# Kernel tuning notes

Hardware: AMD Instinct MI355X
Metric: run time of the kernel (lower is better)

## Reference

```python
import math
import jax, jax.numpy as jnp
from jax import lax
import numpy as np

D_MODEL = 1024
BATCH = 16
SEQ = 256
DEPTH = 2
DEC_BATCH = 2
DEC_SEQ = 1024
PAST_LEN = 512

GRID_W = 64
HEAD_DIM = 64
MIX_A = D_MODEL // 2
MIX_B = D_MODEL // 4
MIX_C = D_MODEL - MIX_A - MIX_B
N_HEADS_A = MIX_A // (2 * HEAD_DIM)
KEY_DIM_B = HEAD_DIM
VAL_DIM_B = HEAD_DIM
N_HEADS_B = MIX_B // VAL_DIM_B
N_HEADS_C = MIX_C // HEAD_DIM
N_KV_C = N_HEADS_C // 2
GQA_GROUP = N_HEADS_C // N_KV_C
D_FF = 4 * D_MODEL
Q_BLOCK = 128
CHUNK = 64
ROPE_THETA = 10000.0
ROPE_AXIS_PAIRS = HEAD_DIM // 4
ALPHA = (2 * DEPTH) ** 0.25
BETA = (8 * DEPTH) ** -0.25
LN_EPS = 1e-6
RMS_EPS = 1e-6
F_MIN = 1e-6
PROJ_SIZES = (MIX_A, MIX_A, MIX_A,
              N_HEADS_B * KEY_DIM_B, N_HEADS_B * KEY_DIM_B,
              N_HEADS_B * KEY_DIM_B,
              N_HEADS_B * VAL_DIM_B, N_HEADS_B * VAL_DIM_B,
              MIX_C, N_KV_C * HEAD_DIM, N_KV_C * HEAD_DIM)
N_IN = sum(PROJ_SIZES)


def _layernorm(x, g, b):
    xf = x.astype(jnp.float32)
    mu = jnp.mean(xf, axis=-1, keepdims=True)
    var = jnp.mean(jnp.square(xf - mu), axis=-1, keepdims=True)
    return ((xf - mu) * lax.rsqrt(var + LN_EPS)).astype(x.dtype) * g + b


def _rmsnorm(x, g):
    xf = x.astype(jnp.float32)
    y = xf * lax.rsqrt(jnp.mean(jnp.square(xf), axis=-1, keepdims=True) + RMS_EPS)
    return y.astype(x.dtype) * g


def _axial_rope_tables(n_tokens):
    rows = n_tokens // GRID_W
    row = jnp.repeat(jnp.arange(rows, dtype=jnp.float32), GRID_W)
    col = (jnp.arange(rows * GRID_W) % GRID_W).astype(jnp.float32)
    inv = ROPE_THETA ** (-jnp.arange(ROPE_AXIS_PAIRS, dtype=jnp.float32) / ROPE_AXIS_PAIRS)
    ang = jnp.concatenate([row[:, None] * inv, col[:, None] * inv], axis=-1)
    return jnp.cos(ang), jnp.sin(ang)


def _apply_rope(x, cos, sin):
    shp = x.shape
    bshape = (1, cos.shape[0]) + (1,) * (x.ndim - 3) + (cos.shape[1],)
    c, s = cos.reshape(bshape), sin.reshape(bshape)
    xf = x.astype(jnp.float32).reshape(shp[:-1] + (HEAD_DIM // 2, 2))
    x1, x2 = xf[..., 0], xf[..., 1]
    out = jnp.stack([x1 * c - x2 * s, x1 * s + x2 * c], axis=-1)
    return out.reshape(shp).astype(x.dtype)


def _query_block_sweep(fn, q):
    B, T = q.shape[:2]
    nb = T // Q_BLOCK
    qb = jnp.moveaxis(q.reshape((B, nb, Q_BLOCK) + q.shape[2:]), 1, 0)
    out = jnp.moveaxis(lax.map(fn, qb), 0, 1)
    return out.reshape((B, T) + out.shape[3:])


def _diff_attn_block(qb, k, v, lam):
    s = jnp.einsum('bqhmd,bkhmd->bhmqk', qb, k).astype(jnp.float32) * HEAD_DIM ** -0.5
    p = jax.nn.softmax(s, axis=-1)
    w = p[:, :, 0] - lam * p[:, :, 1]
    return jnp.einsum('bhqk,bkhe->bqhe', w.astype(v.dtype), v)


def _gqa_block(qb, k, v):
    s = jnp.einsum('bqngd,bknd->bngqk', qb, k).astype(jnp.float32) * HEAD_DIM ** -0.5
    p = jax.nn.softmax(s, axis=-1).astype(v.dtype)
    return jnp.einsum('bngqk,bknd->bqngd', p, v)


def _log_forget(x, lb):
    lb = lb.astype(jnp.float32)
    f = lb + (1.0 - lb) * jax.nn.sigmoid(x.astype(jnp.float32))
    return jnp.log(jnp.maximum(f, F_MIN))


def _hgrn2_scan(q, k, v, g, s0):
    B, T, H, DK = q.shape
    DV = v.shape[-1]
    nc = T // CHUNK

    def chunks(a):
        a = a.astype(jnp.float32).reshape((B, nc, CHUNK) + a.shape[2:])
        return jnp.moveaxis(a, 1, 0)

    causal = jnp.tril(jnp.ones((CHUNK, CHUNK), dtype=bool))[None, :, :, None, None]

    def step(S, xs):
        qc, kc, vc, gc = xs
        b = jnp.cumsum(gc, axis=1)
        o_inter = jnp.einsum('bthk,bhkv->bthv', qc * jnp.exp(b), S)
        diff = b[:, :, None] - b[:, None, :]
        decay = jnp.where(causal, jnp.exp(jnp.where(causal, diff, 0.0)), 0.0)
        attn = jnp.einsum('bthk,bshk,btshk->bths', qc, kc, decay)
        o_intra = jnp.einsum('bths,bshv->bthv', attn, vc)
        b_end = b[:, -1]
        S = jnp.exp(b_end)[..., None] * S + jnp.einsum(
            'bshk,bshv->bhkv', kc * jnp.exp(b_end[:, None] - b), vc)
        return S, o_inter + o_intra

    s_fin, o = lax.scan(step, s0.astype(jnp.float32), (chunks(q), chunks(k), chunks(v), chunks(g)))
    return jnp.moveaxis(o, 0, 1).reshape(B, T, H, DV), s_fin


def _token_mixer(h, lp, li, rope, ctx):
    B, T, _ = h.shape
    z = h @ lp['w_in']
    qa, ka, va, qb, fb_f, fb_b, ib, gb, qc, kc, vc = jnp.split(
        z, np.cumsum(PROJ_SIZES)[:-1].tolist(), axis=-1)
    qa = qa.reshape(B, T, N_HEADS_A, 2, HEAD_DIM)
    ka = ka.reshape(B, T, N_HEADS_A, 2, HEAD_DIM)
    va = va.reshape(B, T, N_HEADS_A, 2 * HEAD_DIM)
    qc = _rmsnorm(qc.reshape(B, T, N_HEADS_C, HEAD_DIM), lp['qnorm_g'])
    kc = _rmsnorm(kc.reshape(B, T, N_KV_C, HEAD_DIM), lp['knorm_g'])
    vc = vc.reshape(B, T, N_KV_C, HEAD_DIM)
    if ctx is None:
        ka_all, va_all, kc_all, vc_all = ka, va, kc, vc
        s0_f = s0_b = jnp.zeros((B, N_HEADS_B, KEY_DIM_B, VAL_DIM_B), jnp.float32)
    else:
        cos, sin = rope
        qa = _apply_rope(qa, cos, sin)
        qc = _apply_rope(qc, cos, sin)
        ka_all = jnp.concatenate([_apply_rope(ka, cos, sin), ctx[0]], axis=1)
        va_all = jnp.concatenate([va, ctx[1]], axis=1)
        kc_all = jnp.concatenate([_apply_rope(kc, cos, sin), ctx[2]], axis=1)
        vc_all = jnp.concatenate([vc, ctx[3]], axis=1)
        s0_f, s0_b = ctx[4], ctx[5]

    lam_init = 0.8 - 0.6 * math.exp(-0.3 * li)
    lam = (jnp.exp(jnp.sum(lp['lam_q1'].astype(jnp.float32) * lp['lam_k1'].astype(jnp.float32)))
           - jnp.exp(jnp.sum(lp['lam_q2'].astype(jnp.float32) * lp['lam_k2'].astype(jnp.float32)))
           + lam_init)
    oa = _query_block_sweep(lambda q: _diff_attn_block(q, ka_all, va_all, lam), qa)
    oa = _rmsnorm(oa, lp['subln_g']) * (1.0 - lam_init)

    g_f = _log_forget(fb_f, lp['lb_fwd']).reshape(B, T, N_HEADS_B, KEY_DIM_B)
    g_b = _log_forget(fb_b, lp['lb_bwd']).reshape(B, T, N_HEADS_B, KEY_DIM_B)
    qb = jax.nn.silu(qb).reshape(B, T, N_HEADS_B, KEY_DIM_B)
    vb = ib.reshape(B, T, N_HEADS_B, VAL_DIM_B)
    flip = lambda a: jnp.flip(a, axis=1)
    o_f, s_f = _hgrn2_scan(qb, -jnp.expm1(g_f), vb, g_f, s0_f)
    o_b, s_b = _hgrn2_scan(flip(qb), -jnp.expm1(flip(g_b)), flip(vb), flip(g_b), s0_b)
    ob = (o_f + flip(o_b)).astype(h.dtype)
    ob = _rmsnorm(ob, lp['gnorm_g']) * jax.nn.silu(gb.reshape(B, T, N_HEADS_B, VAL_DIM_B))

    oc = _query_block_sweep(lambda q: _gqa_block(q, kc_all, vc_all),
                            qc.reshape(B, T, N_KV_C, GQA_GROUP, HEAD_DIM))

    mixed = jnp.concatenate([oa.reshape(B, T, MIX_A), ob.reshape(B, T, MIX_B),
                             oc.reshape(B, T, MIX_C)], axis=-1)
    own = (ka, va, kc, vc, s_f.astype(h.dtype), s_b.astype(h.dtype))
    return mixed @ lp['w_out'], own


def _layer(x, mod, lp, li, rope, ctx):
    sh1, sc1, g1, sh2, sc2, g2 = jnp.split(mod, 6, axis=-1)
    m, own = _token_mixer(x * (1.0 + sc1) + sh1, lp, li, rope, ctx)
    x = _layernorm(ALPHA * x + g1 * m, lp['ln1_g'], lp['ln1_b'])
    hid = jnp.square(jax.nn.relu((x * (1.0 + sc2) + sh2) @ lp['w_ff1']))
    x = _layernorm(ALPHA * x + g2 * (hid @ lp['w_ff2']), lp['ln2_g'], lp['ln2_b'])
    return x, own


def setup_inputs(seed: int = 0) -> dict:
    key = jax.random.key(seed)
    ks = jax.random.split(key, 32)
    f32 = jnp.float32
    nrm = lambda k, shape, s=1.0: s * jax.random.normal(k, shape, f32)
    return {
        'x_prompt': nrm(ks[0], (BATCH, SEQ, D_MODEL)),
        'x_sample': nrm(ks[1], (DEC_BATCH, DEC_SEQ, D_MODEL)),
        'cache_a_k': nrm(ks[2], (DEC_BATCH, DEPTH, PAST_LEN, N_HEADS_A, 2, HEAD_DIM)),
        'cache_a_v': nrm(ks[3], (DEC_BATCH, DEPTH, PAST_LEN, N_HEADS_A, 2 * HEAD_DIM)),
        'cache_c_k': nrm(ks[4], (DEC_BATCH, DEPTH, PAST_LEN, N_KV_C, HEAD_DIM)),
        'cache_c_v': nrm(ks[5], (DEC_BATCH, DEPTH, PAST_LEN, N_KV_C, HEAD_DIM)),
        'state_b_fwd': nrm(ks[6], (DEC_BATCH, DEPTH, N_HEADS_B, KEY_DIM_B, VAL_DIM_B)),
        'state_b_bwd': nrm(ks[7], (DEC_BATCH, DEPTH, N_HEADS_B, KEY_DIM_B, VAL_DIM_B)),
        'c': nrm(ks[8], (DEC_BATCH, D_MODEL)),
        'c_ctx': nrm(ks[9], (D_MODEL,)),
        'w_ada': nrm(ks[10], (DEPTH, D_MODEL, 6 * D_MODEL), 0.5 * D_MODEL ** -0.5),
        'b_ada': nrm(ks[11], (DEPTH, 6 * D_MODEL), 0.02),
        'w_in': nrm(ks[12], (DEPTH, D_MODEL, N_IN), D_MODEL ** -0.5),
        'w_out': nrm(ks[13], (DEPTH, MIX_A + MIX_B + MIX_C, D_MODEL), BETA * (MIX_A + MIX_B + MIX_C) ** -0.5),
        'lam_q1': nrm(ks[14], (DEPTH, HEAD_DIM), 0.1),
        'lam_k1': nrm(ks[15], (DEPTH, HEAD_DIM), 0.1),
        'lam_q2': nrm(ks[16], (DEPTH, HEAD_DIM), 0.1),
        'lam_k2': nrm(ks[17], (DEPTH, HEAD_DIM), 0.1),
        'subln_g': 1.0 + nrm(ks[18], (DEPTH, 2 * HEAD_DIM), 0.02),
        'lb_logits_fwd': nrm(ks[19], (DEPTH, N_HEADS_B * KEY_DIM_B), 0.5),
        'lb_logits_bwd': nrm(ks[20], (DEPTH, N_HEADS_B * KEY_DIM_B), 0.5),
        'gnorm_g': 1.0 + nrm(ks[21], (DEPTH, VAL_DIM_B), 0.02),
        'qnorm_g': 1.0 + nrm(ks[22], (DEPTH, HEAD_DIM), 0.02),
        'knorm_g': 1.0 + nrm(ks[23], (DEPTH, HEAD_DIM), 0.02),
        'ln1_g': 1.0 + nrm(ks[24], (DEPTH, D_MODEL), 0.02),
        'ln1_b': nrm(ks[25], (DEPTH, D_MODEL), 0.02),
        'ln2_g': 1.0 + nrm(ks[26], (DEPTH, D_MODEL), 0.02),
        'ln2_b': nrm(ks[27], (DEPTH, D_MODEL), 0.02),
        'w_ff1': nrm(ks[28], (DEPTH, D_MODEL, D_FF), D_MODEL ** -0.5),
        'w_ff2': nrm(ks[29], (DEPTH, D_FF, D_MODEL), BETA * D_FF ** -0.5),
    }


def reference(x_prompt, x_sample, cache_a_k, cache_a_v, cache_c_k, cache_c_v, state_b_fwd,
              state_b_bwd, c, c_ctx, w_ada, b_ada, w_in, w_out, lam_q1, lam_k1, lam_q2, lam_k2,
              subln_g, lb_logits_fwd, lb_logits_bwd, gnorm_g, qnorm_g, knorm_g, ln1_g, ln1_b,
              ln2_g, ln2_b, w_ff1, w_ff2):
    sm_f = jax.nn.softmax(lb_logits_fwd.astype(jnp.float32), axis=0)
    sm_b = jax.nn.softmax(lb_logits_bwd.astype(jnp.float32), axis=0)
# ... rest of the reference not shown
```

## Files before the change

### kernel.hip

```cpp
#include <hip/hip_runtime.h>
#include <hip/hip_cooperative_groups.h>
#include <stdint.h>
#include <stdio.h>
namespace cg = cooperative_groups;

#ifndef MULTI_LAUNCH
#define MULTI_LAUNCH 0
#endif

#define DI __device__ __forceinline__
typedef unsigned short u16;
using bf16x8 = __attribute__((ext_vector_type(8))) short;
using f32x4 = __attribute__((ext_vector_type(4))) float;
typedef __bf16 bf2_t __attribute__((ext_vector_type(2)));
typedef float f2_t __attribute__((ext_vector_type(2)));
typedef unsigned u32x4 __attribute__((ext_vector_type(4)));
typedef unsigned u32x2 __attribute__((ext_vector_type(2)));

constexpr int D = 1024, NTOK = 6144, NCTX = 4096, NIN = 3328, DFF = 4096;
constexpr float ALPHA = 1.41421356237309515f;
constexpr float LOG2E = 1.44269504088896341f;
constexpr int LDS_BYTES = 75776;
constexpr int NPHASE = 18;

// ... 613 lines not shown
    else if (type == T_IB) dst = (float*)(p.ws + O_HI);
    else dst = (float*)(p.ws + O_HSG);
    float lbv[4] = {0.f, 0.f, 0.f, 0.f};
    if ((type == T_FF || type == T_FB) && li == 1) {
      const float* lg = (type == T_FF) ? p.in[19] : p.in[20];
#pragma unroll
      for (int j = 0; j < 4; ++j) {
        int c = cbase + j * 16 + l16;
        lbv[j] = 1.f / (1.f + expf(lg[c] - lg[256 + c]));
      }
    }
#pragma unroll
    for (int i = 0; i < 4; ++i)
#pragma unroll
      for (int r = 0; r < 4; ++r) {
        size_t base = (size_t)(R0 + i * 16 + q4 * 4 + r) * 256 + cbase;
#pragma unroll
        for (int j = 0; j < 4; ++j) {
          float v = acc[i][j][r];
          float o;
          if (type == T_QB || type == T_GB) o = v * __frcp_rn(1.f + __expf(-v));
          else if (type == T_IB) o = v;
          else {
            float sg = __frcp_rn(1.f + __expf(-v));
            float f = lbv[j] + (1.f - lbv[j]) * sg;
            o = __logf(fmaxf(f, 1e-6f));
          }
          dst[base + j * 16 + l16] = o;
        }
      }
  }
}

template <int EPI>
DI void gemm_phase(const P& p, const GA& g, int li, char* smem) {
  const int NT = g.N >> 7;
  const int xcd = blockIdx.x & 7, lb = blockIdx.x >> 3, nlb = gridDim.x >> 3;
  if (lb >= nlb) return;
  u32x4 ra0[4], rb0[4], ra1[4], rb1[4];
  bool primed = false;
  for (int t = lb; t < 6 * NT; t += nlb) {
    int mt = xcd * 6 + t % 6, nt = t / 6;
    const int tn = (t + nlb < 6 * NT) ? t + nlb : t;
    const int nmt = xcd * 6 + tn % 6, nnt = tn / 6;
    gemm_tile<EPI>(p, g, li, mt * 128, nt * 128, smem, ra0, rb0, ra1, rb1, primed, nmt * 128, nnt * 128);
    primed = true;
  }
}


template <int KW, int DV>
DI void attn_gload(const u16* Kb, int kstride, const u16* VT, int L, int kb, int tid, u32x4 (&kr)[KW / 32], u32x4 (&vr)[DV / 32]) {
  constexpr int KPR = 256 / (KW / 8);
  const unsigned koff = (unsigned)(tid / (KW / 8)) * (unsigned)kstride + (unsigned)(tid % (KW / 8)) * 8u;
  const unsigned voff = (unsigned)(tid >> 3) * (unsigned)L + (unsigned)(tid & 7) * 8u;
#pragma unroll
  for (int i = 0; i < KW / 32; ++i) {
    const u16* kbp = Kb + (size_t)(kb * 64 + KPR * i) * kstride;
    kr[i] = *(const u32x4*)(kbp + koff);
  }
#pragma unroll
  for (int i = 0; i < DV / 32; ++i) {
    const u16* vbp = VT + (size_t)(32 * i) * L + kb * 64;
    vr[i] = *(const u32x4*)(vbp + voff);
  }
}
template <int KW, int DV>
DI void attn_lstore(u16* sK, u16* sV, int tid, const u32x4 (&kr)[KW / 32], const u32x4 (&vr)[DV / 32]) {
  constexpr int KS = KW + 8;
#pragma unroll
  for (int i = 0; i < KW / 32; ++i) {
    int idx = tid + 256 * i;
    int key = idx / (KW / 8), cc = idx % (KW / 8);
    *(u32x4*)(sK + key * KS + cc * 8) = kr[i];
  }
#pragma unroll
  for (int i = 0; i < DV / 32; ++i) {
    int idx = tid + 256 * i;
    int row = idx >> 3, cc = idx & 7;
    *(u32x4*)(sV + row * 72 + cc * 8) = vr[i];
  }
}

template <int KW, int DV>
DI void attn_compute(const u16* sK, const u16* sV, int kfo, int l16, int q4, const bf16x8& qf0, const bf16x8& qf1,
                     f32x4 (&o)[DV / 16], float& m, float& l) {
  constexpr int KS = KW + 8, NDT = DV / 16;
  const float c = 0.125f * LOG2E;
  f32x4 st[4];
#pragma unroll
  for (int kt = 0; kt < 4; ++kt) {
    const u16* kp = sK + (kt * 16 + l16) * KS + kfo + q4 * 8;
    bf16x8 k0 = *(const bf16x8*)kp;
    bf16x8 k1 = *(const bf16x8*)(kp + 32);
    f32x4 z = {0.f, 0.f, 0.f, 0.f};
    z = MFMA16(k0, qf0, z);
    st[kt] = MFMA16(k1, qf1, z);
  }
  float bm = st[0][0];
#pragma unroll
  for (int kt = 0; kt < 4; ++kt)
#pragma unroll
    for (int r = 0; r < 4; ++r) bm = fmaxf(bm, st[kt][r]);
  bm = fmaxf(bm, shx(bm, 16));
  bm = fmaxf(bm, shx(bm, 32));
  const float mn = fmaxf(m, bm);
  const float alpha = ex2((m - mn) * c);
  m = mn;
  float ps = 0.f;
#pragma unroll
  for (int kt = 0; kt < 4; ++kt)
#pragma unroll
    for (int r = 0; r < 4; ++r) {
      float pv = ex2((st[kt][r] - mn) * c);
      st[kt][r] = pv;
      ps += pv;
    }
  l = l * alpha + ps;
#pragma unroll
  for (int d = 0; d < NDT; ++d) {
    o[d][0] *= alpha; o[d][1] *= alpha; o[d][2] *= alpha; o[d][3] *= alpha;
  }
#pragma unroll
  for (int ks = 0; ks < 2; ++ks) {
    u32x4 pu;
    pu.x = pack2(st[2 * ks][0], st[2 * ks][1]);
    pu.y = pack2(st[2 * ks][2], st[2 * ks][3]);
    pu.z = pack2(st[2 * ks + 1][0], st[2 * ks + 1][1]);
    pu.w = pack2(st[2 * ks + 1][2], st[2 * ks + 1][3]);
    bf16x8 pf = __builtin_bit_cast(bf16x8, pu);
#pragma unroll
    for (int d = 0; d < NDT; ++d) {
      const u16* vp = sV + (d * 16 + l16) * 72 + ks * 32 + q4 * 4;
      u32x2 v0 = *(const u32x2*)vp;
      u32x2 v1 = *(const u32x2*)(vp + 16);
      u32x4 vu = {v0.x, v0.y, v1.x, v1.y};
      bf16x8 vf = __builtin_bit_cast(bf16x8, vu);
      o[d] = MFMA16(vf, pf, o[d]);
    }
  }
}

template <int KW, int DV, bool DIFF>
DI void attn_item(const u16* Q, int qstride, int qcol, int qrow0, const u16* Kb, int kstride, const u16* VT, int L,
                          int nkeys, u16* mixed, int mixcol, float lam, float postscale, const float* subg, char* smem) {
  const int tid = ltid(), lane = tid & 63, wid = tid >> 6, l16 = lane & 15, q4 = lane >> 4;
  const int qsub = wid & 1, var = wid >> 1;
  constexpr int KS = KW + 8;
  constexpr int STAGE = 64 * KS + DV * 72;
  u16* sK0 = (u16*)smem;
  u16* sV0 = sK0 + 64 * KS;
  u16* sK1 = sK0 + STAGE;
  u16* sV1 = sV0 + STAGE;
  constexpr int KPT = KW / 32, VPT = DV / 32, NDT = DV / 16;
  const int kfo = DIFF ? var * 64 : 0;

  const u16* qp = Q + (size_t)(qrow0 + qsub * 16 + l16) * qstride + qcol + var * 64 + q4 * 8;
  const bf16x8 qf0 = *(const bf16x8*)qp;
  const bf16x8 qf1 = *(const bf16x8*)(qp + 32);

  u32x4 kr0[KPT], vr0[VPT], kr1[KPT], vr1[VPT];
  f32x4 o[NDT];
#pragma unroll
  for (int d = 0; d < NDT; ++d) o[d] = f32x4{0.f, 0.f, 0.f, 0.f};
  float m = -INFINITY, l = 0.f;
  const int nkb = nkeys >> 6;
#define SB0 __builtin_amdgcn_sched_barrier(0)
  attn_gload<KW, DV>(Kb, kstride, VT, L, 0, tid, kr0, vr0);
  SB0;
  attn_gload<KW, DV>(Kb, kstride, VT, L, 1, tid, kr1, vr1);
  SB0;
  __syncthreads();
  attn_lstore<KW, DV>(sK0, sV0, tid, kr0, vr0);
  SB0;
  attn_gload<KW, DV>(Kb, kstride, VT, L, 2, tid, kr0, vr0);
  SB0;
  __syncthreads();
#pragma unroll 1
  for (int kb = 0; kb < nkb - 4; kb += 2) {
    SB0;
    attn_lstore<KW, DV>(sK1, sV1, tid, kr1, vr1);
    SB0;
    attn_gload<KW, DV>(Kb, kstride, VT, L, kb + 3, tid, kr1, vr1);
    SB0;
    attn_compute<KW, DV>(sK0, sV0, kfo, l16, q4, qf0, qf1, o, m, l);
    __syncthreads();
    SB0;
    attn_lstore<KW, DV>(sK0, sV0, tid, kr0, vr0);
    SB0;
    attn_gload<KW, DV>(Kb, kstride, VT, L, kb + 4, tid, kr0, vr0);
    SB0;
    attn_compute<KW, DV>(sK1, sV1, kfo, l16, q4, qf0, qf1, o, m, l);
    __syncthreads();
  }
  SB0;
  attn_lstore<KW, DV>(sK1, sV1, tid, kr1, vr1);
  SB0;
  attn_gload<KW, DV>(Kb, kstride, VT, L, nkb - 1, tid, kr1, vr1);
  SB0;
  attn_compute<KW, DV>(sK0, sV0, kfo, l16, q4, qf0, qf1, o, m, l);
  __syncthreads();
  SB0;
  attn_lstore<KW, DV>(sK0, sV0, tid, kr0, vr0);
  SB0;
  attn_compute<KW, DV>(sK1, sV1, kfo, l16, q4, qf0, qf1, o, m, l);
  __syncthreads();
  SB0;
  attn_lstore<KW, DV>(sK1, sV1, tid, kr1, vr1);
  SB0;
  attn_compute<KW, DV>(sK0, sV0, kfo, l16, q4, qf0, qf1, o, m, l);
  __syncthreads();
  SB0;
  attn_compute<KW, DV>(sK1, sV1, kfo, l16, q4, qf0, qf1, o, m, l);
  __syncthreads();
#undef SB0
  l += shx(l, 16);
  l += shx(l, 32);
  const float inv = 1.f / l;
  const int row = qrow0 + qsub * 16 + l16;
  if constexpr (DIFF) {
    __syncthreads();
    float* sO = (float*)smem;
    if (var == 1) {
#pragma unroll
      for (int d = 0; d < NDT; ++d)
        *(float4*)(sO + (qsub * 16 + l16) * 132 + d * 16 + q4 * 4) =
            make_float4(o[d][0] * inv, o[d][1] * inv, o[d][2] * inv, o[d][3] * inv);
    }
    __syncthreads();
    if (var == 0) {
      float ss = 0.f;
#pragma unroll
      for (int d = 0; d < NDT; ++d) {
        float4 o1 = *(const float4*)(sO + (qsub * 16 + l16) * 132 + d * 16 + q4 * 4);
        o[d][0] = o[d][0] * inv - lam * o1.x;
        o[d][1] = o[d][1] * inv - lam * o1.y;
        o[d][2] = o[d][2] * inv - lam * o1.z;
        o[d][3] = o[d][3] * inv - lam * o1.w;
        ss += o[d][0] * o[d][0] + o[d][1] * o[d][1] + o[d][2] * o[d][2] + o[d][3] * o[d][3];
      }
      ss += shx(ss, 16);
      ss += shx(ss, 32);
      const float rs = rsqrtf(ss * (1.f / 128.f) + 1e-6f) * postscale;
      float4 ggv[NDT];
#pragma unroll
      for (int d = 0; d < NDT; ++d) ggv[d] = *(const float4*)(subg + d * 16 + q4 * 4);
#pragma unroll
      for (int d = 0; d < NDT; ++d) {
        float4 gg = ggv[d];
        uint2 ov;
        ov.x = pack2(o[d][0] * rs * gg.x, o[d][1] * rs * gg.y);
        ov.y = pack2(o[d][2] * rs * gg.z, o[d][3] * rs * gg.w);
        *(uint2*)(mixed + (size_t)row * 1024 + mixcol + d * 16 + q4 * 4) = ov;
      }
    }
  } else {
#pragma unroll
    for (int d = 0; d < NDT; ++d) {
      uint2 ov;
      ov.x = pack2(o[d][0] * inv, o[d][1] * inv);
      ov.y = pack2(o[d][2] * inv, o[d][3] * inv);
      *(uint2*)(mixed + (size_t)row * 1024 + mixcol + var * 64 + d * 16 + q4 * 4) = ov;
    }
  }
}

DI void attnA_item(const P& p, int li, int it, char* smem) {
  const int lane = ltid() & 63;
  float d1 = p.in[14][li * 64 + lane] * p.in[15][li * 64 + lane];
  float d2 = p.in[16][li * 64 + lane] * p.in[17][li * 64 + lane];
#pragma unroll
  for (int s = 1; s < 64; s <<= 1) { d1 += shx(d1, s); d2 += shx(d2, s); }
  const float lam_init = 0.8f - 0.6f * expf(-0.3f * (float)li);
  const float lam = expf(d1) - expf(d2) + lam_init;
  const u16* QA = (const u16*)(p.ws + O_QA);
  u16* mixed = (u16*)(p.ws + O_MIXED);
  const float* subg = p.in[18] + li * 128;
  int qrow0, L;
  const u16 *Kb, *VT;
  int h;
  if (it < 256) {
    int b = it >> 7, qb = it & 31;
    h = (it >> 5) & 3;
    Kb = (const u16*)(p.ws + O_KALAT) + (size_t)(li * 2 + b) * 1536 * 512 + h * 128;
    VT = (const u16*)(p.ws + O_VTALAT) + (size_t)((li * 2 + b) * 4 + h) * 128 * 1536;
    qrow0 = NCTX + b * 1024 + qb * 32;
    L = 1536;
  } else {
    it -= 256;
    int b = it >> 5, qb = it & 7;
    h = (it >> 3) & 3;
    Kb = (const u16*)(p.ws + O_KACTX) + (size_t)b * 256 * 512 + h * 128;
    VT = (const u16*)(p.ws + O_VTACTX) + (size_t)(b * 4 + h) * 128 * 256;
    qrow0 = b * 256 + qb * 32;
    L = 256;
  }
  attn_item<128, 128, true>(QA, 512, h * 128, qrow0, Kb, 512, VT, L, L, mixed, h * 128, lam, 1.f - lam_init, subg, smem);
}
DI void attnC_item(const P& p, int li, int it, char* smem) {
  const u16* QC = (const u16*)(p.ws + O_QC);
  u16* mixed = (u16*)(p.ws + O_MIXED);
  int qrow0, L, n;
  const u16 *Kb, *VT;
  if (it < 128) {
    int b = it >> 6, qb = it & 31;
    n = (it >> 5) & 1;
    Kb = (const u16*)(p.ws + O_KCLAT) + (size_t)(li * 2 + b) * 1536 * 128 + n * 64;
    VT = (const u16*)(p.ws + O_VTCLAT) + (size_t)((li * 2 + b) * 2 + n) * 64 * 1536;
    qrow0 = NCTX + b * 1024 + qb * 32;
    L = 1536;
  } else {
    it -= 128;
    int b = it >> 4, qb = it & 7;
    n = (it >> 3) & 1;
    Kb = (const u16*)(p.ws + O_KCCTX) + (size_t)b * 256 * 128 + n * 64;
    VT = (const u16*)(p.ws + O_VTCCTX) + (size_t)(b * 2 + n) * 64 * 256;
    qrow0 = b * 256 + qb * 32;
    L = 256;
  }
  attn_item<64, 64, false>(QC, 256, n * 128, qrow0, Kb, 128, VT, L, L, mixed, 768 + n * 128, 0.f, 1.f, nullptr, smem);
}

DI void h1_item(const P& p, int item, char* smem) {
  const int tid = ltid(), lane = tid & 63, w = tid >> 6, l16 = lane & 15, q4 = lane >> 4;
  const int dir = item & 1, h = (item >> 1) & 3, tc = item >> 3;
  const int row0 = tc * 64;
  float* sQ = (float*)smem;
  float* sB = sQ + 64 * 68;
  float* sK = sB + 64 * 68;
  u16* sVT = (u16*)(sK + 64 * 68);
  float* sTot = (float*)(sVT + 64 * 72);
  const float* HQ = (const float*)(p.ws + O_HQ);
  const float* HG = (const float*)(p.ws + (dir ? O_HGB : O_HGF));
  const float* HI = (const float*)(p.ws + O_HI);
  float* OI = (float*)(p.ws + O_OI) + (size_t)dir * NTOK * 256;
  u16* QE = (u16*)(p.ws + O_QE) + (size_t)dir * NTOK * 256;
  float* KV = (float*)(p.ws + O_KV) + (size_t)item * 4096;
  float* DEC = (float*)(p.ws + O_DEC) + (size_t)item * 64;

  __syncthreads();
#pragma unroll
  for (int i = 0; i < 4; ++i) {
    int idx = tid + 256 * i;
    int lo = idx >> 4, c4 = idx & 15;
    int row = dir ? row0 + 63 - lo : row0 + lo;
    size_t off = (size_t)row * 256 + h * 64 + c4 * 4;
    *(float4*)(sQ + lo * 68 + c4 * 4) = *(const float4*)(HQ + off);
    *(float4*)(sB + lo * 68 + c4 * 4) = *(const float4*)(HG + off);
    float4 v = *(const float4*)(HI + off);
    sVT[(c4 * 4 + 0) * 72 + lo] = f2bf(v.x);
    sVT[(c4 * 4 + 1) * 72 + lo] = f2bf(v.y);
    sVT[(c4 * 4 + 2) * 72 + lo] = f2bf(v.z);
    sVT[(c4 * 4 + 3) * 72 + lo] = f2bf(v.w);
  }
  __syncthreads();
  {
    const int k = tid & 63, part = tid >> 6;
    float run = 0.f;
#pragma unroll 4
    for (int e = 0; e < 16; ++e) {
      int i = part * 16 + e;
      float g = sB[i * 68 + k];
      sK[i * 68 + k] = 1.f - ex2(g * LOG2E);
      run += g * LOG2E;
      sB[i * 68 + k] = run;
    }
    sTot[part * 64 + k] = run;
    __syncthreads();
    float add = 0.f;
    for (int pp = 0; pp < part; ++pp) add += sTot[pp * 64 + k];
    if (part > 0)
      for (int e = 0; e < 16; ++e) sB[(part * 16 + e) * 68 + k] += add;
  }
  __syncthreads();
#pragma unroll
  for (int i = 0; i < 4; ++i) {
    int idx = tid + 256 * i;
    int lo = idx >> 4, c4 = idx & 15;
    int row = dir ? row0 + 63 - lo : row0 + lo;
    f32x4 q = *(const f32x4*)(sQ + lo * 68 + c4 * 4);
    f32x4 bb = *(const f32x4*)(sB + lo * 68 + c4 * 4);
    u32x2 o;
    o.x = pack2(q.x * ex2(bb.x), q.y * ex2(bb.y));
    o.y = pack2(q.z * ex2(bb.z), q.w * ex2(bb.w));
    *(u32x2*)(QE + (size_t)row * 256 + h * 64 + c4 * 4) = o;
  }
  {
    const int I = w;
    bf16x8 qs[2];
    f32x4 rr[2][2];
#pragma unroll
    for (int s = 0; s < 2; ++s) {
      const int kk0 = s * 32 + q4 * 8;
      if (I > 0) {
        rr[s][0] = *(const f32x4*)(sB + (16 * I - 1) * 68 + kk0);
        rr[s][1] = *(const f32x4*)(sB + (16 * I - 1) * 68 + kk0 + 4);
      } else {
        rr[s][0] = f32x4{0.f, 0.f, 0.f, 0.f};
        rr[s][1] = rr[s][0];
      }
// ... 241 lines not shown
        bbv[i] = *(const f32x4*)(lnb + c);
      }
    }
#pragma unroll
    for (int i = 0; i < 4; ++i) {
      const int c = (lane + 64 * i) * 4;
      f32x4 v = xv[i];
      f32x4 sc = scv[i] + 1.f;
      f32x4 sh = shv[i];
      if (stats != nullptr) v = (v - mu) * rs * ggv[i] + bbv[i];
      v = v * sc + sh;
      u32x2 o;
      o.x = pack2(v.x, v.y);
      o.y = pack2(v.z, v.w);
      *(u32x2*)(dst + (size_t)row * 1024 + c) = o;
    }
  }
}

DI void final_ln(const P& p) {
  const int lane = ltid() & 63, wid = ltid() >> 6;
  const float* X = (const float*)(p.ws + O_XPRE2);
  const float* ST = (const float*)(p.ws + O_ST2);
  const float* g = p.in[26] + 1024;
  const float* bb = p.in[27] + 1024;
  for (int it = blockIdx.x; it < NTOK / 4; it += gridDim.x) {
    int row = it * 4 + wid;
    float s1 = 0.f, s2 = 0.f;
    if (lane < 16) {
      float2 v = *(const float2*)(ST + (size_t)row * 32 + lane * 2);
      s1 = v.x;
      s2 = v.y;
    }
#pragma unroll
    for (int s = 1; s < 16; s <<= 1) { s1 += shx(s1, s); s2 += shx(s2, s); }
    s1 = __shfl(s1, 0, 64);
    s2 = __shfl(s2, 0, 64);
    float mu = s1 * (1.f / 1024.f);
    float rs = rsqrtf(fmaxf(s2 * (1.f / 1024.f) - mu * mu, 0.f) + 1e-6f);
    float* out = p.out + (row < NCTX ? OUT_YP + (size_t)row * 1024 : OUT_YS + (size_t)(row - NCTX) * 1024);
    float4 xv[4], gv[4], bv[4];
#pragma unroll
    for (int i = 0; i < 4; ++i) {
      int c = (lane + 64 * i) * 4;
      xv[i] = *(const float4*)(X + (size_t)row * 1024 + c);
      gv[i] = *(const float4*)(g + c);
      bv[i] = *(const float4*)(bb + c);
    }
#pragma unroll
    for (int i = 0; i < 4; ++i) {
      int c = (lane + 64 * i) * 4;
      float4 x = xv[i];
      float4 gg = gv[i];
      float4 b4 = bv[i];
      *(float4*)(out + c) = make_float4((x.x - mu) * rs * gg.x + b4.x, (x.y - mu) * rs * gg.y + b4.y,
                                         (x.z - mu) * rs * gg.z + b4.z, (x.w - mu) * rs * gg.w + b4.w);
    }
  }
}

DI void run_phase(const P& p, int ph, char* smem, int sub = 0) {
  if (ph == 0) { phase0(p, smem); return; }
  if (ph == NPHASE - 1) { final_ln(p); return; }
  const int li = (ph - 1) >> 3, s = (ph - 1) & 7;
  float* XPRE1 = (float*)(p.ws + O_XPRE1);
  float* XPRE2 = (float*)(p.ws + O_XPRE2);
  float* ST1 = (float*)(p.ws + O_ST1);
  float* ST2 = (float*)(p.ws + O_ST2);
  GA g;
  g.mods = (const float*)(p.ws + O_MODS) + li * 3 * 6144;
  g.a16 = (const u16*)(p.ws + O_ABF); g.xout = nullptr; g.sout = nullptr; g.hid = nullptr;
  g.alo = nullptr; g.ahi = nullptr; g.stats = nullptr; g.lng = nullptr; g.lnb = nullptr; g.sc_off = 0; g.sh_off = 0;
  const float* xin_lo = li == 0 ? p.in[0] : XPRE2;
  const float* xin_hi = li == 0 ? p.in[1] : XPRE2 + (size_t)NCTX * 1024;
  const float* xin_st = li == 0 ? nullptr : ST2;
  const float* xin_g = p.in[26] + (li == 0 ? 0 : (li - 1) * 1024);
  const float* xin_b = p.in[27] + (li == 0 ? 0 : (li - 1) * 1024);
  if (s == 0) {
    ln_apply(p, xin_lo, xin_hi, xin_st, xin_g, xin_b, g.mods, 1024, 0);
  } else if (s == 1) {
    g.bt = (const u16*)(p.ws + O_WTIN) + (size_t)li * NIN * D; g.K = D; g.N = NIN;
    gemm_phase<0>(p, g, li, smem);
  } else if (s == 2) {
    for (int it = blockIdx.x; it < 1664; it += gridDim.x) {
      if (it >= 384 && it < 1152) h1_item(p, it - 384, smem);
      else if (it >= 256 && it < 384) attnC_item(p, li, it - 256, smem);
      else attnA_item(p, li, it < 256 ? it : it - 896, smem);
    }
  } else if (s == 3) {
    for (int it = blockIdx.x; it < 640; it += gridDim.x) {
      if (it < 384) h2_item(p, li, it, smem);
      else attnC_item(p, li, it - 384 + 128, smem);
    }
  } else if (s == 4) {
    g.alo = xin_lo; g.ahi = xin_hi; g.stats = xin_st; g.lng = xin_g; g.lnb = xin_b;
    g.sc_off = 2048;
    g.a16 = (const u16*)(p.ws + O_MIXED);
    g.bt = (const u16*)(p.ws + O_WTOUT) + (size_t)li * D * D; g.K = D; g.N = D;
    g.xout = XPRE1; g.sout = ST1;
    gemm_phase<1>(p, g, li, smem);
  } else if (s == 5) {
    ln_apply(p, XPRE1, XPRE1 + (size_t)NCTX * 1024, ST1, p.in[24] + li * 1024, p.in[25] + li * 1024, g.mods, 4096, 3072);
  } else if (s == 6) {
    g.bt = (const u16*)(p.ws + O_WTFF1) + (size_t)li * DFF * D; g.K = D; g.N = DFF;
    g.hid = (u16*)(p.ws + O_HID);
    gemm_phase<2>(p, g, li, smem);
  } else {
    g.alo = XPRE1; g.ahi = XPRE1 + (size_t)NCTX * 1024; g.stats = ST1; g.lng = p.in[24] + li * 1024; g.lnb = p.in[25] + li * 1024;
    g.sc_off = 5120;
    g.a16 = (const u16*)(p.ws + O_HID);
    g.bt = (const u16*)(p.ws + O_WTFF2) + (size_t)li * D * DFF; g.K = DFF; g.N = D;
    g.xout = XPRE2; g.sout = ST2;
    gemm_phase<1>(p, g, li, smem);
  }
}

#define XB_TMO      128
#define XB_XCNT(j)  (256  + 64 * (j))
#define XB_XSUB(j)  (1280 + 64 * (j))
#define XB_XGEN(j)  (2304 + 64 * (j))
#define XB_TOP      3328
#define XB_TOPGEN   3392
#define XCD_BAR_WORDS 3456
#define XB_SPIN_CAP (1u << 20)
#define LAS __attribute__((address_space(3)))
DI unsigned xb_ld(unsigned* p) { return __hip_atomic_load(p, __ATOMIC_RELAXED, __HIP_MEMORY_SCOPE_AGENT); }
DI unsigned xb_add(unsigned* p, unsigned v) { return __hip_atomic_fetch_add(p, v, __ATOMIC_RELAXED, __HIP_MEMORY_SCOPE_AGENT); }
DI unsigned xb_xcc_id() { return (unsigned)__builtin_amdgcn_s_getreg((3 << 11) | 20) & 0xFu; }
#define XB_SPIN(cond, bar) do { unsigned _sp = 0; while (cond) { __builtin_amdgcn_s_sleep(1); \
    if ((++_sp & 255u) == 0u) { if (xb_ld(&(bar)[XB_TMO])) break; if (_sp > XB_SPIN_CAP) { atomicAdd(&(bar)[XB_TMO], 1u); break; } } } } while (0)
struct XcdBarrier { unsigned* bar; unsigned x; volatile LAS unsigned* st; };
DI XcdBarrier xcd_barrier_post(unsigned* bar, volatile LAS unsigned* st) {
  XcdBarrier b; b.bar = bar; b.x = xb_xcc_id(); b.st = st;
  if (threadIdx.x == 0) (void)xb_add(&bar[XB_XCNT(b.x)], 1u);
  return b;
}
DI void xcd_barrier_complete(unsigned* bar, unsigned x, unsigned& nloc, unsigned& nx) {
  const unsigned G = gridDim.x * gridDim.y * gridDim.z;
  unsigned sum, cnt, mine, sp = 0u;
  for (;;) {
    sum = 0u; cnt = 0u; mine = 0u;
#pragma unroll
    for (unsigned j = 0; j < 16; ++j) { const unsigned c = xb_ld(&bar[XB_XCNT(j)]); sum += c; cnt += (c > 0u) ? 1u : 0u; mine = (j == x) ? c : mine; }
    if (sum == G) break;
    __builtin_amdgcn_s_sleep(1);
    if ((++sp & 255u) == 0u) { if (xb_ld(&bar[XB_TMO])) break; if (sp > XB_SPIN_CAP) { atomicAdd(&bar[XB_TMO], 1u); break; } }
  }
  nloc = mine > 0u ? mine : 1u; nx = cnt > 0u ? cnt : 1u;
}
DI void xcd_barrier(const XcdBarrier& b) {
  asm volatile("s_waitcnt vmcnt(0)" ::: "memory");
  __syncthreads();
  if (threadIdx.x == 0) {
    unsigned* bar = b.bar;
    __builtin_amdgcn_s_waitcnt(0);
    unsigned nloc = b.st[0], nx = b.st[1];
    if (nloc == 0u) { xcd_barrier_complete(bar, b.x, nloc, nx); b.st[0] = nloc; b.st[1] = nx; }
    const unsigned old = xb_add(&bar[XB_XSUB(b.x)], 1u);
    const unsigned gen = old / nloc;
    if (old + 1u == (gen + 1u) * nloc) {
      __builtin_amdgcn_fence(__ATOMIC_RELEASE, "agent");
      asm volatile("s_waitcnt vmcnt(0)" ::: "memory");
      const unsigned og = xb_add(&bar[XB_TOP], 1u);
      const unsigned tg = og / nx;
      if (og + 1u == (tg + 1u) * nx) xb_add(&bar[XB_TOPGEN], 1u);
      else XB_SPIN(xb_ld(&bar[XB_TOPGEN]) == tg, bar);
      __builtin_amdgcn_fence(__ATOMIC_ACQUIRE, "agent");
      xb_add(&bar[XB_XGEN(b.x)], 1u);
      asm volatile("s_waitcnt vmcnt(0)" ::: "memory");
    } else {
      XB_SPIN(xb_ld(&bar[XB_XGEN(b.x)]) == gen, bar);
      __builtin_amdgcn_fence(__ATOMIC_ACQUIRE, "agent");
      asm volatile("s_waitcnt vmcnt(0)" ::: "memory");
    }
  }
  __syncthreads();
}
constexpr size_t O_BAR = O_END1;
static_assert(O_BAR + XCD_BAR_WORDS * 4 <= (size_t)256 * 1024 * 1024, "barrier words must fit");

#if !MULTI_LAUNCH
__global__ void __launch_bounds__(256, 2) mega_kernel(P p) {
  extern __shared__ __attribute__((aligned(16))) char smem[];
  cg::grid_group grid = cg::this_grid();
  if (p.ws == nullptr) grid.sync();
  if (threadIdx.x == 0) *(uint4*)(smem + LDS_BYTES - 16) = make_uint4(0u, 0u, 0u, 0u);
  __syncthreads();
  XcdBarrier xb = xcd_barrier_post((unsigned*)(p.ws + O_BAR), (volatile LAS unsigned*)(smem + LDS_BYTES - 16));
  run_phase(p, 0, smem); xcd_barrier(xb);
  run_phase(p, 1, smem); xcd_barrier(xb);
  run_phase(p, 2, smem); xcd_barrier(xb);
  run_phase(p, 3, smem); xcd_barrier(xb);
  run_phase(p, 4, smem); xcd_barrier(xb);
  run_phase(p, 5, smem); xcd_barrier(xb);
  run_phase(p, 6, smem); xcd_barrier(xb);
  run_phase(p, 7, smem); xcd_barrier(xb);
  run_phase(p, 8, smem); xcd_barrier(xb);
  run_phase(p, 9, smem); xcd_barrier(xb);
  run_phase(p, 10, smem); xcd_barrier(xb);
  run_phase(p, 11, smem); xcd_barrier(xb);
  run_phase(p, 12, smem); xcd_barrier(xb);
  run_phase(p, 13, smem); xcd_barrier(xb);
  run_phase(p, 14, smem); xcd_barrier(xb);
  run_phase(p, 15, smem); xcd_barrier(xb);
  run_phase(p, 16, smem); xcd_barrier(xb);
  run_phase(p, 17, smem);
}
#define MAIN_KERNEL mega_kernel
#else
__global__ void __launch_bounds__(256, 2) phase_kernel(P p, int ph, int sub) {
  extern __shared__ __attribute__((aligned(16))) char smem[];
  run_phase(p, ph, smem, sub);
}
#define MAIN_KERNEL phase_kernel
#endif

extern "C" void kernel_launch(void* const* d_in, const int* in_sizes, int n_in, void* d_out, int out_size, void* d_ws,
                              size_t ws_size, hipStream_t stream) {
  static int grid_blocks = 0;
  if (!grid_blocks) {
    int dev = 0, cus = 0, per_cu = 0;
    (void)hipGetDevice(&dev);
    (void)hipDeviceGetAttribute(&cus, hipDeviceAttributeMultiprocessorCount, dev);
    (void)hipFuncSetAttribute((const void*)MAIN_KERNEL, hipFuncAttributeMaxDynamicSharedMemorySize, LDS_BYTES);
    (void)hipOccupancyMaxActiveBlocksPerMultiprocessor(&per_cu, MAIN_KERNEL, 256, LDS_BYTES);
    if (per_cu > 2) per_cu = 2;
    if (per_cu < 1) per_cu = 1;
    grid_blocks = cus * per_cu;
  }
  P p{};
  for (int i = 0; i < 30; ++i) p.in[i] = (const float*)d_in[i];
  p.out = (float*)d_out;
  p.ws = (char*)d_ws;
#if MULTI_LAUNCH
  for (int ph = 0; ph < NPHASE; ++ph) {
    phase_kernel<<<dim3(grid_blocks), dim3(256), LDS_BYTES, stream>>>(p, ph, 0);
#ifdef DUP_MASK
    int bit = (ph == 0) ? 8 : (ph == NPHASE - 1 ? 9 : (ph - 1) & 7);
    if ((DUP_MASK >> bit) & 1) phase_kernel<<<dim3(grid_blocks), dim3(256), LDS_BYTES, stream>>>(p, ph, DUP_SUB);
#endif
  }
#else
  (void)hipMemsetAsync((char*)d_ws + O_BAR, 0, XCD_BAR_WORDS * 4, stream);
  void* args[] = {&p};
  hipError_t e = hipLaunchCooperativeKernel((void*)mega_kernel, dim3(grid_blocks), dim3(256), args, LDS_BYTES, stream);
  if (e != hipSuccess) fprintf(stderr, "cooperative launch failed: %s (grid %d)\n", hipGetErrorString(e), grid_blocks);
#endif
}
```

Measured before the change: 911.3 us.

## Process two query tiles per attention block and rebalance phase-2 work assignment

Each attention work item now handles 64 query rows instead of 32: every wave keeps two 16-row query fragments, so each K/V tile loaded into LDS feeds twice as many MFMAs and the item count halves. The K/V prefetch pipeline shrinks from two register stages to one, which frees registers for the doubled accumulators. Phase 2 gets a static per-block assignment for a 512-block grid that pairs attention items with HGRN items to balance load. The multi-launch path is templated per phase. Register pressure rises and the shallower prefetch may expose more global-load latency.

Result: faster. 882.4 us (-3.2%).

```diff
diff --git a/kernel.hip b/kernel.hip
--- a/kernel.hip
+++ b/kernel.hip
@@ -719,53 +719,63 @@
   }
 }
 
-template <int KW, int DV>
-DI void attn_compute(const u16* sK, const u16* sV, int kfo, int l16, int q4, const bf16x8& qf0, const bf16x8& qf1,
-                     f32x4 (&o)[DV / 16], float& m, float& l) {
+template <int KW, int DV, int NQ>
+DI void attn_compute(const u16* sK, const u16* sV, int kfo, int l16, int q4, const bf16x8 (&qf)[NQ][2],
+                     f32x4 (&o)[NQ][DV / 16], float (&m)[NQ], float (&l)[NQ]) {
   constexpr int KS = KW + 8, NDT = DV / 16;
   const float c = 0.125f * LOG2E;
-  f32x4 st[4];
+  f32x4 st[NQ][4];
 #pragma unroll
   for (int kt = 0; kt < 4; ++kt) {
     const u16* kp = sK + (kt * 16 + l16) * KS + kfo + q4 * 8;
     bf16x8 k0 = *(const bf16x8*)kp;
     bf16x8 k1 = *(const bf16x8*)(kp + 32);
-    f32x4 z = {0.f, 0.f, 0.f, 0.f};
-    z = MFMA16(k0, qf0, z);
-    st[kt] = MFMA16(k1, qf1, z);
-  }
-  float bm = st[0][0];
-#pragma unroll
-  for (int kt = 0; kt < 4; ++kt)
-#pragma unroll
-    for (int r = 0; r < 4; ++r) bm = fmaxf(bm, st[kt][r]);
-  bm = fmaxf(bm, shx(bm, 16));
-  bm = fmaxf(bm, shx(bm, 32));
-  const float mn = fmaxf(m, bm);
-  const float alpha = ex2((m - mn) * c);
-  m = mn;
-  float ps = 0.f;
-#pragma unroll
-  for (int kt = 0; kt < 4; ++kt)
-#pragma unroll
-    for (int r = 0; r < 4; ++r) {
-      float pv = ex2((st[kt][r] - mn) * c);
-      st[kt][r] = pv;
-      ps += pv;
-    }
-  l = l * alpha + ps;
-#pragma unroll
-  for (int d = 0; d < NDT; ++d) {
-    o[d][0] *= alpha; o[d][1] *= alpha; o[d][2] *= alpha; o[d][3] *= alpha;
+#pragma unroll
+    for (int q = 0; q < NQ; ++q) {
+      f32x4 z = {0.f, 0.f, 0.f, 0.f};
+      z = MFMA16(k0, qf[q][0], z);
+      st[q][kt] = MFMA16(k1, qf[q][1], z);
+    }
+  }
+#pragma unroll
+  for (int q = 0; q < NQ; ++q) {
+    float bm = st[q][0][0];
+#pragma unroll
+    for (int kt = 0; kt < 4; ++kt)
+#pragma unroll
+      for (int r = 0; r < 4; ++r) bm = fmaxf(bm, st[q][kt][r]);
+    bm = fmaxf(bm, shx(bm, 16));
+    bm = fmaxf(bm, shx(bm, 32));
+    const float mn = fmaxf(m[q], bm);
+    const float alpha = ex2((m[q] - mn) * c);
+    m[q] = mn;
+    float ps = 0.f;
+#pragma unroll
+    for (int kt = 0; kt < 4; ++kt)
+#pragma unroll
+      for (int r = 0; r < 4; ++r) {
+        float pv = ex2((st[q][kt][r] - mn) * c);
+        st[q][kt][r] = pv;
+        ps += pv;
+      }
+    l[q] = l[q] * alpha + ps;
+#pragma unroll
+    for (int d = 0; d < NDT; ++d) {
+      o[q][d][0] *= alpha; o[q][d][1] *= alpha; o[q][d][2] *= alpha; o[q][d][3] *= alpha;
+    }
   }
 #pragma unroll
   for (int ks = 0; ks < 2; ++ks) {
-    u32x4 pu;
-    pu.x = pack2(st[2 * ks][0], st[2 * ks][1]);
-    pu.y = pack2(st[2 * ks][2], st[2 * ks][3]);
-    pu.z = pack2(st[2 * ks + 1][0], st[2 * ks + 1][1]);
-    pu.w = pack2(st[2 * ks + 1][2], st[2 * ks + 1][3]);
-    bf16x8 pf = __builtin_bit_cast(bf16x8, pu);
+    bf16x8 pf[NQ];
+#pragma unroll
+    for (int q = 0; q < NQ; ++q) {
+      u32x4 pu;
+      pu.x = pack2(st[q][2 * ks][0], st[q][2 * ks][1]);
+      pu.y = pack2(st[q][2 * ks][2], st[q][2 * ks][3]);
+      pu.z = pack2(st[q][2 * ks + 1][0], st[q][2 * ks + 1][1]);
+      pu.w = pack2(st[q][2 * ks + 1][2], st[q][2 * ks + 1][3]);
+      pf[q] = __builtin_bit_cast(bf16x8, pu);
+    }
 #pragma unroll
     for (int d = 0; d < NDT; ++d) {
       const u16* vp = sV + (d * 16 + l16) * 72 + ks * 32 + q4 * 4;
@@ -773,7 +783,8 @@
       u32x2 v1 = *(const u32x2*)(vp + 16);
       u32x4 vu = {v0.x, v0.y, v1.x, v1.y};
       bf16x8 vf = __builtin_bit_cast(bf16x8, vu);
-      o[d] = MFMA16(vf, pf, o[d]);
+#pragma unroll
+      for (int q = 0; q < NQ; ++q) o[q][d] = MFMA16(vf, pf[q], o[q][d]);
     }
   }
 }
@@ -781,6 +792,7 @@
 template <int KW, int DV, bool DIFF>
 DI void attn_item(const u16* Q, int qstride, int qcol, int qrow0, const u16* Kb, int kstride, const u16* VT, int L,
                           int nkeys, u16* mixed, int mixcol, float lam, float postscale, const float* subg, char* smem) {
+  constexpr int NQ = 2;
   const int tid = ltid(), lane = tid & 63, wid = tid >> 6, l16 = lane & 15, q4 = lane >> 4;
   const int qsub = wid & 1, var = wid >> 1;
   constexpr int KS = KW + 8;
@@ -792,112 +804,119 @@
   constexpr int KPT = KW / 32, VPT = DV / 32, NDT = DV / 16;
   const int kfo = DIFF ? var * 64 : 0;
 
-  const u16* qp = Q + (size_t)(qrow0 + qsub * 16 + l16) * qstride + qcol + var * 64 + q4 * 8;
-  const bf16x8 qf0 = *(const bf16x8*)qp;
-  const bf16x8 qf1 = *(const bf16x8*)(qp + 32);
-
-  u32x4 kr0[KPT], vr0[VPT], kr1[KPT], vr1[VPT];
-  f32x4 o[NDT];
-#pragma unroll
-  for (int d = 0; d < NDT; ++d) o[d] = f32x4{0.f, 0.f, 0.f, 0.f};
-  float m = -INFINITY, l = 0.f;
+  bf16x8 qf[NQ][2];
+#pragma unroll
+  for (int q = 0; q < NQ; ++q) {
+    const u16* qp = Q + (size_t)(qrow0 + qsub * 32 + q * 16 + l16) * qstride + qcol + var * 64 + q4 * 8;
+    qf[q][0] = *(const bf16x8*)qp;
+    qf[q][1] = *(const bf16x8*)(qp + 32);
+  }
+
+  u32x4 kr0[KPT], vr0[VPT];
+  f32x4 o[NQ][NDT];
+  float m[NQ], l[NQ];
+#pragma unroll
+  for (int q = 0; q < NQ; ++q) {
+    m[q] = -INFINITY;
+    l[q] = 0.f;
+#pragma unroll
+    for (int d = 0; d < NDT; ++d) o[q][d] = f32x4{0.f, 0.f, 0.f, 0.f};
+  }
   const int nkb = nkeys >> 6;
 #define SB0 __builtin_amdgcn_sched_barrier(0)
+#define ACOMP(SK, SV) attn_compute<KW, DV, NQ>(SK, SV, kfo, l16, q4, qf, o, m, l)
   attn_gload<KW, DV>(Kb, kstride, VT, L, 0, tid, kr0, vr0);
   SB0;
-  attn_gload<KW, DV>(Kb, kstride, VT, L, 1, tid, kr1, vr1);
-  SB0;
   __syncthreads();
   attn_lstore<KW, DV>(sK0, sV0, tid, kr0, vr0);
   SB0;
-  attn_gload<KW, DV>(Kb, kstride, VT, L, 2, tid, kr0, vr0);
+  attn_gload<KW, DV>(Kb, kstride, VT, L, 1, tid, kr0, vr0);
   SB0;
   __syncthreads();
 #pragma unroll 1
-  for (int kb = 0; kb < nkb - 4; kb += 2) {
+  for (int kb = 0; kb < nkb - 2; kb += 2) {
     SB0;
-    attn_lstore<KW, DV>(sK1, sV1, tid, kr1, vr1);
+    attn_lstore<KW, DV>(sK1, sV1, tid, kr0, vr0);
     SB0;
-    attn_gload<KW, DV>(Kb, kstride, VT, L, kb + 3, tid, kr1, vr1);
+    attn_gload<KW, DV>(Kb, kstride, VT, L, kb + 2, tid, kr0, vr0);
     SB0;
-    attn_compute<KW, DV>(sK0, sV0, kfo, l16, q4, qf0, qf1, o, m, l);
+    ACOMP(sK0, sV0);
     __syncthreads();
     SB0;
     attn_lstore<KW, DV>(sK0, sV0, tid, kr0, vr0);
     SB0;
-    attn_gload<KW, DV>(Kb, kstride, VT, L, kb + 4, tid, kr0, vr0);
+    attn_gload<KW, DV>(Kb, kstride, VT, L, kb + 3, tid, kr0, vr0);
     SB0;
-    attn_compute<KW, DV>(sK1, sV1, kfo, l16, q4, qf0, qf1, o, m, l);
+    ACOMP(sK1, sV1);
     __syncthreads();
   }
   SB0;
-  attn_lstore<KW, DV>(sK1, sV1, tid, kr1, vr1);
-  SB0;
-  attn_gload<KW, DV>(Kb, kstride, VT, L, nkb - 1, tid, kr1, vr1);
-  SB0;
-  attn_compute<KW, DV>(sK0, sV0, kfo, l16, q4, qf0, qf1, o, m, l);
-  __syncthreads();
-  SB0;
-  attn_lstore<KW, DV>(sK0, sV0, tid, kr0, vr0);
-  SB0;
-  attn_compute<KW, DV>(sK1, sV1, kfo, l16, q4, qf0, qf1, o, m, l);
-  __syncthreads();
-  SB0;
-  attn_lstore<KW, DV>(sK1, sV1, tid, kr1, vr1);
-  SB0;
-  attn_compute<KW, DV>(sK0, sV0, kfo, l16, q4, qf0, qf1, o, m, l);
-  __syncthreads();
-  SB0;
-  attn_compute<KW, DV>(sK1, sV1, kfo, l16, q4, qf0, qf1, o, m, l);
+  attn_lstore<KW, DV>(sK1, sV1, tid, kr0, vr0);
+  SB0;
+  ACOMP(sK0, sV0);
+  __syncthreads();
+  SB0;
+  ACOMP(sK1, sV1);
   __syncthreads();
 #undef SB0
-  l += shx(l, 16);
-  l += shx(l, 32);
-  const float inv = 1.f / l;
-  const int row = qrow0 + qsub * 16 + l16;
+#undef ACOMP
+  float inv[NQ];
+#pragma unroll
+  for (int q = 0; q < NQ; ++q) {
+    float lt = l[q];
+    lt += shx(lt, 16);
+    lt += shx(lt, 32);
+    inv[q] = 1.f / lt;
+  }
   if constexpr (DIFF) {
-    __syncthreads();
     float* sO = (float*)smem;
     if (var == 1) {
 #pragma unroll
-      for (int d = 0; d < NDT; ++d)
-        *(float4*)(sO + (qsub * 16 + l16) * 132 + d * 16 + q4 * 4) =
-            make_float4(o[d][0] * inv, o[d][1] * inv, o[d][2] * inv, o[d][3] * inv);
+      for (int q = 0; q < NQ; ++q)
+#pragma unroll
+        for (int d = 0; d < NDT; ++d)
+          *(f32x4*)(sO + (qsub * 32 + q * 16 + l16) * 132 + d * 16 + q4 * 4) = o[q][d] * inv[q];
     }
     __syncthreads();
     if (var == 0) {
-      float ss = 0.f;
+      f32x4 ggv[NDT];
+#pragma unroll
+      for (int d = 0; d < NDT; ++d) ggv[d] = *(const f32x4*)(subg + d * 16 + q4 * 4);
+#pragma unroll
+      for (int q = 0; q < NQ; ++q) {
+        const int row = qrow0 + qsub * 32 + q * 16 + l16;
+        float ss = 0.f;
+#pragma unroll
+        for (int d = 0; d < NDT; ++d) {
+          f32x4 o1 = *(const f32x4*)(sO + (qsub * 32 + q * 16 + l16) * 132 + d * 16 + q4 * 4);
+          o[q][d] = o[q][d] * inv[q] - lam * o1;
+          ss += o[q][d][0] * o[q][d][0] + o[q][d][1] * o[q][d][1] + o[q][d][2] * o[q][d][2] + o[q][d][3] * o[q][d][3];
+        }
+        ss += shx(ss, 16);
+        ss += shx(ss, 32);
+        const float rs = rsqrtf(ss * (1.f / 128.f) + 1e-6f) * postscale;
+#pragma unroll
+        for (int d = 0; d < NDT; ++d) {
+          f32x4 v = o[q][d] * rs * ggv[d];
+          u32x2 ov;
+          ov.x = pack2(v.x, v.y);
+          ov.y = pack2(v.z, v.w);
+          *(u32x2*)(mixed + (size_t)row * 1024 + mixcol + d * 16 + q4 * 4) = ov;
+        }
+      }
+    }
+  } else {
+#pragma unroll
+    for (int q = 0; q < NQ; ++q) {
+      const int row = qrow0 + qsub * 32 + q * 16 + l16;
 #pragma unroll
       for (int d = 0; d < NDT; ++d) {
-        float4 o1 = *(const float4*)(sO + (qsub * 16 + l16) * 132 + d * 16 + q4 * 4);
-        o[d][0] = o[d][0] * inv - lam * o1.x;
-        o[d][1] = o[d][1] * inv - lam * o1.y;
-        o[d][2] = o[d][2] * inv - lam * o1.z;
-        o[d][3] = o[d][3] * inv - lam * o1.w;
-        ss += o[d][0] * o[d][0] + o[d][1] * o[d][1] + o[d][2] * o[d][2] + o[d][3] * o[d][3];
-      }
-      ss += shx(ss, 16);
-      ss += shx(ss, 32);
-      const float rs = rsqrtf(ss * (1.f / 128.f) + 1e-6f) * postscale;
-      float4 ggv[NDT];
-#pragma unroll
-      for (int d = 0; d < NDT; ++d) ggv[d] = *(const float4*)(subg + d * 16 + q4 * 4);
-#pragma unroll
-      for (int d = 0; d < NDT; ++d) {
-        float4 gg = ggv[d];
-        uint2 ov;
-        ov.x = pack2(o[d][0] * rs * gg.x, o[d][1] * rs * gg.y);
-        ov.y = pack2(o[d][2] * rs * gg.z, o[d][3] * rs * gg.w);
-        *(uint2*)(mixed + (size_t)row * 1024 + mixcol + d * 16 + q4 * 4) = ov;
-      }
-    }
-  } else {
-#pragma unroll
-    for (int d = 0; d < NDT; ++d) {
-      uint2 ov;
-      ov.x = pack2(o[d][0] * inv, o[d][1] * inv);
-      ov.y = pack2(o[d][2] * inv, o[d][3] * inv);
-      *(uint2*)(mixed + (size_t)row * 1024 + mixcol + var * 64 + d * 16 + q4 * 4) = ov;
+        f32x4 v = o[q][d] * inv[q];
+        u32x2 ov;
+        ov.x = pack2(v.x, v.y);
+        ov.y = pack2(v.z, v.w);
+        *(u32x2*)(mixed + (size_t)row * 1024 + mixcol + var * 64 + d * 16 + q4 * 4) = ov;
+      }
     }
   }
 }
@@ -916,20 +935,20 @@
   int qrow0, L;
   const u16 *Kb, *VT;
   int h;
-  if (it < 256) {
-    int b = it >> 7, qb = it & 31;
-    h = (it >> 5) & 3;
+  if (it < 128) {
+    int b = it >> 6, qb = it & 15;
+    h = (it >> 4) & 3;
     Kb = (const u16*)(p.ws + O_KALAT) + (size_t)(li * 2 + b) * 1536 * 512 + h * 128;
     VT = (const u16*)(p.ws + O_VTALAT) + (size_t)((li * 2 + b) * 4 + h) * 128 * 1536;
-    qrow0 = NCTX + b * 1024 + qb * 32;
+    qrow0 = NCTX + b * 1024 + qb * 64;
     L = 1536;
   } else {
-    it -= 256;
-    int b = it >> 5, qb = it & 7;
-    h = (it >> 3) & 3;
+    it -= 128;
+    int b = it >> 4, qb = it & 3;
+    h = (it >> 2) & 3;
     Kb = (const u16*)(p.ws + O_KACTX) + (size_t)b * 256 * 512 + h * 128;
     VT = (const u16*)(p.ws + O_VTACTX) + (size_t)(b * 4 + h) * 128 * 256;
-    qrow0 = b * 256 + qb * 32;
+    qrow0 = b * 256 + qb * 64;
     L = 256;
   }
   attn_item<128, 128, true>(QA, 512, h * 128, qrow0, Kb, 512, VT, L, L, mixed, h * 128, lam, 1.f - lam_init, subg, smem);
@@ -939,20 +958,20 @@
   u16* mixed = (u16*)(p.ws + O_MIXED);
   int qrow0, L, n;
   const u16 *Kb, *VT;
-  if (it < 128) {
-    int b = it >> 6, qb = it & 31;
-    n = (it >> 5) & 1;
+  if (it < 64) {
+    int b = it >> 5, qb = it & 15;
+    n = (it >> 4) & 1;
     Kb = (const u16*)(p.ws + O_KCLAT) + (size_t)(li * 2 + b) * 1536 * 128 + n * 64;
     VT = (const u16*)(p.ws + O_VTCLAT) + (size_t)((li * 2 + b) * 2 + n) * 64 * 1536;
-    qrow0 = NCTX + b * 1024 + qb * 32;
+    qrow0 = NCTX + b * 1024 + qb * 64;
     L = 1536;
   } else {
-    it -= 128;
-    int b = it >> 4, qb = it & 7;
-    n = (it >> 3) & 1;
+    it -= 64;
+    int b = it >> 3, qb = it & 3;
+    n = (it >> 2) & 1;
     Kb = (const u16*)(p.ws + O_KCCTX) + (size_t)b * 256 * 128 + n * 64;
     VT = (const u16*)(p.ws + O_VTCCTX) + (size_t)(b * 2 + n) * 64 * 256;
-    qrow0 = b * 256 + qb * 32;
+    qrow0 = b * 256 + qb * 64;
     L = 256;
   }
   attn_item<64, 64, false>(QC, 256, n * 128, qrow0, Kb, 128, VT, L, L, mixed, 768 + n * 128, 0.f, 1.f, nullptr, smem);
@@ -1360,15 +1379,32 @@
     g.bt = (const u16*)(p.ws + O_WTIN) + (size_t)li * NIN * D; g.K = D; g.N = NIN;
     gemm_phase<0>(p, g, li, smem);
   } else if (s == 2) {
-    for (int it = blockIdx.x; it < 1664; it += gridDim.x) {
-      if (it >= 384 && it < 1152) h1_item(p, it - 384, smem);
-      else if (it >= 256 && it < 384) attnC_item(p, li, it - 256, smem);
-      else attnA_item(p, li, it < 256 ? it : it - 896, smem);
+    if (gridDim.x == 512 && sub == 0) {
+      const int b = blockIdx.x;
+      if (b < 128) {
+        attnA_item(p, li, b, smem);
+      } else if (b < 192) {
+        attnC_item(p, li, b - 128, smem);
+        h1_item(p, b - 128, smem);
+      } else {
+        const int j = b - 192;
+        h1_item(p, 64 + j, smem);
+        h1_item(p, 64 + 320 + j, smem);
+        if (j < 64) h1_item(p, 64 + 640 + j, smem);
+        else attnA_item(p, li, 128 + (j - 64), smem);
+      }
+    } else {
+      const int it_lo = sub == 2 ? 128 : (sub == 3 ? 192 : (sub == 4 ? 960 : 0)), it_hi = sub == 1 ? 128 : (sub == 2 ? 192 : (sub == 3 ? 960 : 1216));
+      for (int it = it_lo + blockIdx.x; it < it_hi; it += gridDim.x) {
+        if (it >= 192 && it < 960) h1_item(p, it - 192, smem);
+        else if (it >= 128 && it < 192) attnC_item(p, li, it - 128, smem);
+        else attnA_item(p, li, it < 128 ? it : it - 832, smem);
+      }
     }
   } else if (s == 3) {
-    for (int it = blockIdx.x; it < 640; it += gridDim.x) {
+    for (int it = blockIdx.x; it < 512; it += gridDim.x) {
       if (it < 384) h2_item(p, li, it, smem);
-      else attnC_item(p, li, it - 384 + 128, smem);
+      else attnC_item(p, li, it - 384 + 64, smem);
     }
   } else if (s == 4) {
     g.alo = xin_lo; g.ahi = xin_hi; g.stats = xin_st; g.lng = xin_g; g.lnb = xin_b;
@@ -1486,11 +1522,16 @@
 }
 #define MAIN_KERNEL mega_kernel
 #else
-__global__ void __launch_bounds__(256, 2) phase_kernel(P p, int ph, int sub) {
+template <int PH>
+__global__ void __launch_bounds__(256, 2) phase_kernel(P p, int sub) {
   extern __shared__ __attribute__((aligned(16))) char smem[];
-  run_phase(p, ph, smem, sub);
-}
-#define MAIN_KERNEL phase_kernel
+  run_phase(p, PH, smem, sub);
+}
+typedef void (*phase_fn)(P, int);
+static phase_fn phase_table[NPHASE] = {phase_kernel<0>, phase_kernel<1>, phase_kernel<2>, phase_kernel<3>, phase_kernel<4>, phase_kernel<5>,
+                                       phase_kernel<6>, phase_kernel<7>, phase_kernel<8>, phase_kernel<9>, phase_kernel<10>, phase_kernel<11>,
+                                       phase_kernel<12>, phase_kernel<13>, phase_kernel<14>, phase_kernel<15>, phase_kernel<16>, phase_kernel<17>};
+#define MAIN_KERNEL phase_kernel<2>
 #endif
 
 extern "C" void kernel_launch(void* const* d_in, const int* in_sizes, int n_in, void* d_out, int out_size, void* d_ws,
@@ -1512,10 +1553,11 @@
   p.ws = (char*)d_ws;
 #if MULTI_LAUNCH
   for (int ph = 0; ph < NPHASE; ++ph) {
-    phase_kernel<<<dim3(grid_blocks), dim3(256), LDS_BYTES, stream>>>(p, ph, 0);
+    (void)hipFuncSetAttribute((const void*)phase_table[ph], hipFuncAttributeMaxDynamicSharedMemorySize, LDS_BYTES);
+    phase_table[ph]<<<dim3(grid_blocks), dim3(256), LDS_BYTES, stream>>>(p, 0);
 #ifdef DUP_MASK
     int bit = (ph == 0) ? 8 : (ph == NPHASE - 1 ? 9 : (ph - 1) & 7);
-    if ((DUP_MASK >> bit) & 1) phase_kernel<<<dim3(grid_blocks), dim3(256), LDS_BYTES, stream>>>(p, ph, DUP_SUB);
+    if ((DUP_MASK >> bit) & 1) phase_table[ph]<<<dim3(grid_blocks), dim3(256), LDS_BYTES, stream>>>(p, DUP_SUB);
 #endif
   }
 #else
```
